# Performance work log

Hardware: AMD Instinct MI355X
Metric: run time of the kernel (lower is better)

## Reference

```python
"""Hybrid decoder trunk: DEPTH layers, each with a gated parallel token-mixing sub-layer and a squared-ReLU MLP sub-layer.

Inputs:
  x         (BATCH, SEQ, D_MODEL) float32   residual stream
  mem       (BATCH, MEM_LEN, D_MODEL) float32  fixed memory tokens
  positions (BATCH, SEQ) int32              absolute token positions (rotary)
  + per-layer learned parameters stacked on a leading DEPTH axis.
Output: (BATCH, SEQ, D_MODEL) residual stream after DEPTH layers.

Per layer:
  h = RMSNorm(x)
  [q/k/v diff | MLA q-latent | MLA kv-latent + rope key | cross q | gate logits] = h @ W_in
  y_diff = DiffAttn(...) @ W_diff_o      (causal differential attention, 8 heads)
  y_mla  = MLA(...)      @ W_mla_o       (causal multi-head latent attention, 8 heads)
  y_mem  = CrossAttn(mem)@ W_cross_o     (4 heads into 256 memory tokens)
  x = x + (sig(g_diff)*y_diff + sig(g_mla)*y_mla + sig(g_mem)*y_mem) @ W_out
  x = x + relu(RMSNorm(x) @ W1)^2 @ W2
"""
import math
import jax, jax.numpy as jnp
from jax import lax
import numpy as np

D_MODEL = 1024
BATCH = 32
SEQ = 2048
DEPTH = 4

MEM_LEN = 256
ROPE_THETA = 10000.0
EPS = 1e-6
Q_BLOCK = 128
MAX_POS_OFFSET = 4096

DIFF_HEADS = 8
DIFF_HEAD_DIM = 64
DIFF_V_DIM = 2 * DIFF_HEAD_DIM
DIFF_QK_W = DIFF_HEADS * 2 * DIFF_HEAD_DIM
DIFF_V_W = DIFF_HEADS * DIFF_V_DIM

MLA_HEADS = 8
MLA_Q_LORA = 384
MLA_KV_LORA = 256
MLA_NOPE_DIM = 64
MLA_ROPE_DIM = 32
MLA_V_DIM = 64
MLA_QK_DIM = MLA_NOPE_DIM + MLA_ROPE_DIM
MLA_V_W = MLA_HEADS * MLA_V_DIM

CROSS_HEADS = 4
CROSS_HEAD_DIM = 128
CROSS_W = CROSS_HEADS * CROSS_HEAD_DIM

N_BRANCHES = 3
D_FF = 4 * D_MODEL

IN_SIZES = (DIFF_QK_W, DIFF_QK_W, DIFF_V_W, MLA_Q_LORA, MLA_KV_LORA + MLA_ROPE_DIM, CROSS_W, N_BRANCHES * D_MODEL)
IN_WIDTH = sum(IN_SIZES)


def rmsnorm(x, gain):
    xf = x.astype(jnp.float32)
    y = xf * lax.rsqrt(jnp.mean(xf * xf, axis=-1, keepdims=True) + EPS)
    return (y * gain.astype(jnp.float32)).astype(x.dtype)


def rotary_tables(positions, dim):
    inv_freq = ROPE_THETA ** (-jnp.arange(0, dim, 2, dtype=jnp.float32) / dim)
    ang = positions.astype(jnp.float32)[..., None] * inv_freq
    return jnp.cos(ang), jnp.sin(ang)


def rotary(x, cos, sin):
    xf = x.astype(jnp.float32)
    x1, x2 = jnp.split(xf, 2, axis=-1)
    return jnp.concatenate([x1 * cos - x2 * sin, x2 * cos + x1 * sin], axis=-1).astype(x.dtype)


def causal_block_attention(q, k, v, scale):
    """q,k: (B,S,H,M,Dk) with M softmax maps per head; v: (B,S,H,Dv).
    Returns (B,S,H,M,Dv): for each map m, softmax_causal(q_m k_m^T) v.
    Queries are swept in blocks of Q_BLOCK rows."""
    B, S, H, M, Dk = q.shape
    nb = S // Q_BLOCK
    qb = q.reshape(B, nb, Q_BLOCK, H, M, Dk).transpose(1, 0, 2, 3, 4, 5)
    key_pos = jnp.arange(S)

    def one_block(args):
        q_blk, blk = args
        s = jnp.einsum('bqhmd,bkhmd->bhmqk', q_blk, k).astype(jnp.float32) * scale
        q_pos = blk * Q_BLOCK + jnp.arange(Q_BLOCK)
        mask = key_pos[None, :] <= q_pos[:, None]
        s = jnp.where(mask, s, -jnp.inf)
        p = jax.nn.softmax(s, axis=-1).astype(v.dtype)
        return jnp.einsum('bhmqk,bkhd->bqhmd', p, v)

    out = lax.map(one_block, (qb, jnp.arange(nb)))
    return out.transpose(1, 0, 2, 3, 4, 5).reshape(B, S, H, M, v.shape[-1])


def diff_attention(q, k, v, q_gain, k_gain, lam_vecs, out_gain, cos, sin, layer_idx):
    B, S, _ = q.shape
    q = q.reshape(B, S, DIFF_HEADS, 2, DIFF_HEAD_DIM)
    k = k.reshape(B, S, DIFF_HEADS, 2, DIFF_HEAD_DIM)
    v = v.reshape(B, S, DIFF_HEADS, DIFF_V_DIM)
    c, s_ = cos[:, :, None, None, :], sin[:, :, None, None, :]
    q = rotary(rmsnorm(q, q_gain), c, s_)
    k = rotary(rmsnorm(k, k_gain), c, s_)
    o = causal_block_attention(q, k, v, DIFF_HEAD_DIM ** -0.5)
    lam_init = 0.8 - 0.6 * math.exp(-0.3 * layer_idx)
    lv = lam_vecs.astype(jnp.float32)
    lam = jnp.exp(jnp.sum(lv[0] * lv[1])) - jnp.exp(jnp.sum(lv[2] * lv[3])) + lam_init
    o = o[:, :, :, 0, :] - lam.astype(o.dtype) * o[:, :, :, 1, :]
    o = rmsnorm(o, out_gain) * (1.0 - lam_init)
    return o.reshape(B, S, DIFF_V_W)


def latent_attention(c_q, c_kv_kr, qa_gain, w_qb, kva_gain, w_kvb, q_gain, k_gain, cos, sin):
    B, S, _ = c_q.shape
    q = (rmsnorm(c_q, qa_gain) @ w_qb).reshape(B, S, MLA_HEADS, MLA_QK_DIM)
    q_nope, q_rope = jnp.split(q, [MLA_NOPE_DIM], axis=-1)
    q_rope = rotary(q_rope, cos[:, :, None, :], sin[:, :, None, :])
    c_kv, k_rope = jnp.split(c_kv_kr, [MLA_KV_LORA], axis=-1)
    kv = (rmsnorm(c_kv, kva_gain) @ w_kvb).reshape(B, S, MLA_HEADS, MLA_NOPE_DIM + MLA_V_DIM)
    k_nope, v = jnp.split(kv, [MLA_NOPE_DIM], axis=-1)
    k_rope = rotary(k_rope, cos, sin)
    k_rope = jnp.broadcast_to(k_rope[:, :, None, :], (B, S, MLA_HEADS, MLA_ROPE_DIM))
    q = rmsnorm(jnp.concatenate([q_nope, q_rope], axis=-1), q_gain)
    k = rmsnorm(jnp.concatenate([k_nope, k_rope], axis=-1), k_gain)
    o = causal_block_attention(q[:, :, :, None, :], k[:, :, :, None, :], v, MLA_QK_DIM ** -0.5)
    return o.reshape(B, S, MLA_V_W)


def memory_cross_attention(q, mem_n, w_mem_kv, q_gain, k_gain):
    B, S, _ = q.shape
    q = rmsnorm(q.reshape(B, S, CROSS_HEADS, CROSS_HEAD_DIM), q_gain)
    kv = (mem_n @ w_mem_kv).reshape(B, mem_n.shape[1], 2, CROSS_HEADS, CROSS_HEAD_DIM)
    k = rmsnorm(kv[:, :, 0], k_gain)
    v = kv[:, :, 1]
    s = jnp.einsum('bshd,bmhd->bhsm', q, k).astype(jnp.float32) * (CROSS_HEAD_DIM ** -0.5)
    p = jax.nn.softmax(s, axis=-1).astype(v.dtype)
    o = jnp.einsum('bhsm,bmhd->bshd', p, v)
    return o.reshape(B, S, CROSS_W)


def setup_inputs(seed: int = 0) -> dict:
    key = jax.random.key(seed)
    ks = iter(jax.random.split(key, 40))
    L = DEPTH

    def nrm(shape, fan_in, scale=1.0):
        return jax.random.normal(next(ks), shape, jnp.float32) * (scale * fan_in ** -0.5)

    def gain(shape):
        return 1.0 + 0.02 * jax.random.normal(next(ks), shape, jnp.float32)

    res_scale = (2 * DEPTH) ** -0.5
    x = jax.random.normal(next(ks), (BATCH, SEQ, D_MODEL), jnp.float32)
    mem = jax.random.normal(next(ks), (BATCH, MEM_LEN, D_MODEL), jnp.float32)
    offset = jax.random.randint(next(ks), (BATCH, 1), 0, MAX_POS_OFFSET, dtype=jnp.int32)
    positions = (offset + jnp.arange(SEQ, dtype=jnp.int32)[None, :]).astype(jnp.int32)
    return {
        "x": x,
        "mem": mem,
        "positions": positions,
        "g_mix": gain((L, D_MODEL)),
        "w_in": nrm((L, D_MODEL, IN_WIDTH), D_MODEL),
        "b_gate": 0.01 * jax.random.normal(next(ks), (L, N_BRANCHES * D_MODEL), jnp.float32),
        "diff_q_gain": gain((L, DIFF_HEAD_DIM)),
        "diff_k_gain": gain((L, DIFF_HEAD_DIM)),
        "diff_lambda": 0.1 * jax.random.normal(next(ks), (L, 4, DIFF_HEAD_DIM), jnp.float32),
        "diff_out_gain": gain((L, DIFF_V_DIM)),
        "w_diff_o": nrm((L, DIFF_V_W, D_MODEL), DIFF_V_W),
        "mla_qa_gain": gain((L, MLA_Q_LORA)),
        "w_mla_qb": nrm((L, MLA_Q_LORA, MLA_HEADS * MLA_QK_DIM), MLA_Q_LORA),
        "mla_kva_gain": gain((L, MLA_KV_LORA)),
        "w_mla_kvb": nrm((L, MLA_KV_LORA, MLA_HEADS * (MLA_NOPE_DIM + MLA_V_DIM)), MLA_KV_LORA),
        "mla_q_gain": gain((L, MLA_QK_DIM)),
        "mla_k_gain": gain((L, MLA_QK_DIM)),
        "w_mla_o": nrm((L, MLA_V_W, D_MODEL), MLA_V_W),
        "mem_gain": gain((L, D_MODEL)),
        "w_mem_kv": nrm((L, D_MODEL, 2 * CROSS_W), D_MODEL),
        "cross_q_gain": gain((L, CROSS_HEAD_DIM)),
        "cross_k_gain": gain((L, CROSS_HEAD_DIM)),
        "w_cross_o": nrm((L, CROSS_W, D_MODEL), CROSS_W),
        "w_out": nrm((L, D_MODEL, D_MODEL), D_MODEL, res_scale),
        "g_mlp": gain((L, D_MODEL)),
        "w_mlp1": nrm((L, D_MODEL, D_FF), D_MODEL),
        "w_mlp2": nrm((L, D_FF, D_MODEL), D_FF, res_scale),
    }


def reference(x, mem, positions, g_mix, w_in, b_gate, diff_q_gain, diff_k_gain, diff_lambda,
              diff_out_gain, w_diff_o, mla_qa_gain, w_mla_qb, mla_kva_gain, w_mla_kvb,
              mla_q_gain, mla_k_gain, w_mla_o, mem_gain, w_mem_kv, cross_q_gain, cross_k_gain,
              w_cross_o, w_out, g_mlp, w_mlp1, w_mlp2):
    B, S, D = x.shape
    cos_d, sin_d = rotary_tables(positions, DIFF_HEAD_DIM)
    cos_r, sin_r = rotary_tables(positions, MLA_ROPE_DIM)
    split_idx = np.cumsum(IN_SIZES)[:-1].tolist()

    for l in range(DEPTH):
        h = rmsnorm(x, g_mix[l])
        dq, dk, dv, c_q, c_kv_kr, xq, gate_logits = jnp.split(h @ w_in[l], split_idx, axis=-1)

        y_diff = diff_attention(dq, dk, dv, diff_q_gain[l], diff_k_gain[l], diff_lambda[l],
                                diff_out_gain[l], cos_d, sin_d, l) @ w_diff_o[l]
        y_mla = latent_attention(c_q, c_kv_kr, mla_qa_gain[l], w_mla_qb[l], mla_kva_gain[l],
                                 w_mla_kvb[l], mla_q_gain[l], mla_k_gain[l], cos_r, sin_r) @ w_mla_o[l]
        mem_n = rmsnorm(mem, mem_gain[l])
        y_mem = memory_cross_attention(xq, mem_n, w_mem_kv[l], cross_q_gain[l], cross_k_gain[l]) @ w_cross_o[l]

        gates = jax.nn.sigmoid((gate_logits + b_gate[l]).reshape(B, S, N_BRANCHES, D))
        merged = gates[:, :, 0] * y_diff + gates[:, :, 1] * y_mla + gates[:, :, 2] * y_mem
        x = x + merged @ w_out[l]

        u = rmsnorm(x, g_mlp[l]) @ w_mlp1[l]
        x = x + jnp.square(jax.nn.relu(u)) @ w_mlp2[l]
    return x
```

## Files before the change

kernel.hip:

```cpp
#include <hip/hip_runtime.h>
#include <hip/hip_cooperative_groups.h>
#include <stdint.h>
#include <stdio.h>
namespace cg = cooperative_groups;

typedef unsigned short bf16_t;
using bf16x8 = __attribute__((ext_vector_type(8))) short;
using f32x16 = __attribute__((ext_vector_type(16))) float;
typedef unsigned u4 __attribute__((ext_vector_type(4)));
typedef unsigned u2 __attribute__((ext_vector_type(2)));
typedef float f4 __attribute__((ext_vector_type(4)));
#define DI __device__ __forceinline__
#define MFMA(a, b, c) __builtin_amdgcn_mfma_f32_32x32x16_bf16((a), (b), (c), 0, 0, 0)

constexpr int T = 65536, DM = 1024, NB = 32, SEQ = 2048, NL = 4, MEML = 256, MEMR = NB * MEML;
constexpr int NTHR = 512;
constexpr int DUP_K = -1;
constexpr float EPSV = 1e-6f;
constexpr int WIN_N = 7424;
constexpr int WIN_GATE0 = 4352;

constexpr size_t MiB = 1024ull * 1024ull;
constexpr size_t OFF_XB = 0;
constexpr size_t OFF_QD = OFF_XB + 128 * MiB;
constexpr size_t OFF_KD = OFF_QD + 128 * MiB;
constexpr size_t OFF_VDT = OFF_KD + 128 * MiB;
constexpr size_t OFF_CQ = OFF_VDT + 128 * MiB;
constexpr size_t OFF_CKV = OFF_CQ + 48 * MiB;
constexpr size_t OFF_KR = OFF_CKV + 32 * MiB;
constexpr size_t OFF_XQ = OFF_KR + 8 * MiB;
constexpr size_t OFF_QM = OFF_XQ + 64 * MiB;
constexpr size_t OFF_KM = OFF_QM + 96 * MiB;
constexpr size_t OFF_VMT = OFF_KM + 96 * MiB;
constexpr size_t OFF_MEMB = OFF_VMT + 64 * MiB;
constexpr size_t OFF_KC = OFF_MEMB + 16 * MiB;
constexpr size_t OFF_VCT = OFF_KC + 8 * MiB;
constexpr size_t OFF_SSQX = OFF_VCT + 8 * MiB;
constexpr size_t OFF_SSQCQ = OFF_SSQX + 2 * MiB;
constexpr size_t OFF_SSQCKV = OFF_SSQCQ + 1 * MiB;
constexpr size_t OFF_SSQMEM = OFF_SSQCKV + 1 * MiB;
constexpr size_t OFF_W = OFF_SSQMEM + 1 * MiB;
constexpr size_t OFF_U = OFF_QD;
constexpr size_t W_IN = 0;
constexpr size_t W_MEM = W_IN + (size_t)WIN_N * 1024;
constexpr size_t W_QB = W_MEM + 1024 * 1024;
constexpr size_t W_KVB = W_QB + 1024 * 384;
constexpr size_t W_DO = W_KVB + 1024 * 256;
constexpr size_t W_MO = W_DO + 1024 * 1024;
constexpr size_t W_CO = W_MO + 1024 * 768;
constexpr size_t W_OUT = W_CO + 1024 * 512;
constexpr size_t W_1 = W_OUT + 1024 * 1024;
constexpr size_t W_2 = W_1 + 4096 * 1024;
constexpr size_t W_END = W_2 + 4096 * 1024;
constexpr size_t WS_NEED = OFF_W + W_END * 2;

constexpr int LDS_ROW = 144;
constexpr int CS_LD = 132;
constexpr int CS_BYTES = 256 * CS_LD * 4;
constexpr int RS_OFF = 2 * 512 * LDS_ROW;
constexpr int LDS_BYTES = RS_OFF + 1024;

__constant__ float INVF64[32] = {1.000000000e+00f,7.498942614e-01f,5.623413324e-01f,4.216965139e-01f,3.162277639e-01f,2.371373773e-01f,1.778279394e-01f,1.333521307e-01f,1.000000015e-01f,7.498941571e-02f,5.623413250e-02f,4.216965288e-02f,3.162277490e-02f,2.371373773e-02f,1.778279431e-02f,1.333521493e-02f,9.999999776e-03f,7.498941850e-03f,5.623413250e-03f,4.216964822e-03f,3.162277630e-03f,2.371373586e-03f,1.778279431e-03f,1.333521446e-03f,1.000000047e-03f,7.498942432e-04f,5.623413017e-04f,4.216965172e-04f,3.162277571e-04f,2.371373703e-04f,1.778279402e-04f,1.333521504e-04f};
__constant__ float INVF32[16] = {1.000000000e+00f,5.623413324e-01f,3.162277639e-01f,1.778279394e-01f,1.000000015e-01f,5.623413250e-02f,3.162277490e-02f,1.778279431e-02f,9.999999776e-03f,5.623413250e-03f,3.162277630e-03f,1.778279431e-03f,1.000000047e-03f,5.623413017e-04f,3.162277571e-04f,1.778279402e-04f};

struct Params {
  const float* in[27];
  float* out;
  char* ws;
  int ph_lo, ph_hi;
  int dupk, per;
};

typedef __bf16 bf2_t __attribute__((ext_vector_type(2)));
typedef float fl2_t __attribute__((ext_vector_type(2)));
DI unsigned pack2(float a, float b) { fl2_t f = {a, b}; bf2_t r = __builtin_convertvector(f, bf2_t); return __builtin_bit_cast(unsigned, r); }
DI u4 pack8(const float* v) { u4 u; u.x = pack2(v[0], v[1]); u.y = pack2(v[2], v[3]); u.z = pack2(v[4], v[5]); u.w = pack2(v[6], v[7]); return u; }
DI int ltid() { int t = threadIdx.x; asm volatile("" : "+v"(t)); return t; }
DI int crow(int i, int h) { return (i & 3) + 8 * (i >> 2) + 4 * h; }
DI void rot_cs(int pos, float invf, float& c, float& s) {
  const float ang = (float)pos * invf;
  const float n = rintf(ang * 0.15915494309189535f);
  float r = fmaf(-n, 6.28318548202514648f, ang);
  r = fmaf(-n, -1.74845553146815e-07f, r);
  const float rf = r * 0.15915494309189535f;
  c = __builtin_amdgcn_cosf(rf);
  s = __builtin_amdgcn_sinf(rf);
}
DI void load8(const float* Cs, int r, int q, float* v) {
  const f4 a = *(const f4*)(Cs + r * CS_LD + q * 8);
  const f4 b = *(const f4*)(Cs + r * CS_LD + q * 8 + 4);
  v[0] = a.x; v[1] = a.y; v[2] = a.z; v[3] = a.w; v[4] = b.x; v[5] = b.y; v[6] = b.z; v[7] = b.w;
}

template <int MI, int NI, int WGN, bool FDB>
DI void gemm_mainloop(const bf16_t* __restrict__ A, int lda, const bf16_t* __restrict__ B, int ldb, int K, f32x16 (&acc)[MI][NI], char* smem) {
  constexpr int BM = (8 / WGN) * MI * 32, BN = WGN * NI * 32;
  constexpr int ASZ = BM * 64, STAGE = (BM + BN) * 64;
  constexpr int NGA = BM / 128, NGB = BN / 128, NLD = NGA + NGB;
  static_assert(4 * STAGE <= RS_OFF, "ring");
  const int tid = ltid(), lane = tid & 63, wave = tid >> 6, l31 = lane & 31, h = lane >> 5;
  const int wu = __builtin_amdgcn_readfirstlane(wave);
  const int wm = wave / WGN, wn = wave % WGN;
  const int lrow = lane >> 2, lchk = (lane & 3) ^ ((lane >> 4) & 3);
  const bf16_t* ga = A + (size_t)(wu * NGA * 16 + lrow) * lda + lchk * 8;
  const bf16_t* gb = B + (size_t)(wu * NGB * 16 + lrow) * ldb + lchk * 8;
#pragma unroll
  for (int mi = 0; mi < MI; ++mi)
#pragma unroll
    for (int ni = 0; ni < NI; ++ni)
#pragma unroll
      for (int i = 0; i < 16; ++i) acc[mi][ni][i] = 0.f;
  auto issue = [&](int j) {
    char* st = smem + (j & 3) * STAGE;
    const int k0 = j * 32;
#pragma unroll
    for (int i = 0; i < NGA; ++i)
      __builtin_amdgcn_global_load_lds((const unsigned*)(ga + (size_t)(i * 16) * lda + k0), (unsigned*)(st + (wu * NGA + i) * 1024), 16, 0, 0);
#pragma unroll
    for (int i = 0; i < NGB; ++i)
      __builtin_amdgcn_global_load_lds((const unsigned*)(gb + (size_t)(i * 16) * ldb + k0), (unsigned*)(st + ASZ + (wu * NGB + i) * 1024), 16, 0, 0);
  };
  asm volatile("s_waitcnt vmcnt(0)" ::: "memory");
  __syncthreads();
  const int nk = K >> 5;
  issue(0); issue(1);
  const int sw = (l31 >> 2) & 3;
  const int oa = (wm * MI * 32 + l31) * 64, ob = ASZ + (wn * NI * 32 + l31) * 64;
  const int c0 = ((0 + h) ^ sw) * 16, c1 = ((2 + h) ^ sw) * 16;
#pragma unroll 1
  for (int j = 0; j < nk; j += 2) {
    asm volatile("s_waitcnt vmcnt(0)" ::: "memory");
    asm volatile("s_waitcnt lgkmcnt(0)" ::: "memory");
    __builtin_amdgcn_s_barrier();
    const char* s0 = smem + (j & 3) * STAGE;
    const char* s1 = smem + ((j + 1) & 3) * STAGE;
    bf16x8 fa[2][MI], fb[2][NI];
#pragma unroll
    for (int mi = 0; mi < MI; ++mi) fa[0][mi] = *(const bf16x8*)(s0 + oa + mi * 2048 + c0);
#pragma unroll
    for (int ni = 0; ni < NI; ++ni) fb[0][ni] = *(const bf16x8*)(s0 + ob + ni * 2048 + c0);
#pragma unroll
    for (int g = 0; g < 4; ++g) {
      if (g < 3) {
        const char* sn = ((g + 1) >> 1) ? s1 : s0;
        const int cn = ((g + 1) & 1) ? c1 : c0;
#pragma unroll
        for (int mi = 0; mi < MI; ++mi) fa[(g + 1) & 1][mi] = *(const bf16x8*)(sn + oa + mi * 2048 + cn);
#pragma unroll
        for (int ni = 0; ni < NI; ++ni) fb[(g + 1) & 1][ni] = *(const bf16x8*)(sn + ob + ni * 2048 + cn);
      }
      __builtin_amdgcn_sched_barrier(0);
#pragma unroll
      for (int mi = 0; mi < MI; ++mi)
#pragma unroll
        for (int ni = 0; ni < NI; ++ni) acc[mi][ni] = MFMA(fa[g & 1][mi], fb[g & 1][ni], acc[mi][ni]);
      __builtin_amdgcn_sched_barrier(0);
      if (g == 0 && j + 2 < nk) issue(j + 2);
      if (g == 1 && j + 3 < nk) issue(j + 3);
    }
  }
  asm volatile("s_waitcnt lgkmcnt(0)" ::: "memory");
  __builtin_amdgcn_s_barrier();
}

DI void fill_rs(float* rs, const float* ssq, int nparts, int pstride, int row0, float invK) {
  const int t = ltid();
  if (t < 256) {
    float r = 1.f;
    if (ssq) {
      float s = 0.f;
      for (int p = 0; p < nparts; ++p) s += ssq[(size_t)p * pstride + row0 + t];
      r = rsqrtf(s * invK + EPSV);
    }
    rs[t] = r;
  }
}

enum { EP_HEADROT = 0, EP_VT, EP_PLAIN, EP_KROPE, EP_NORM128, EP_QB, EP_KVB, EP_RES, EP_MLP1 };

struct Tile {
  int epi, row0, cb;
  bf16_t* dst; int ldd;
  const float* gain;
  float* ssq_out;
  const float* xsrc;
};

DI void map_regular(int it, int bid, int NCB, int& rb, int& CB) {
  const int xcd = bid & 7, slot = bid >> 3;
  const int c = xcd * NCB + it;
  const int cgrp = c >> 5, rgrp = c & 31;
  rb = rgrp * 8 + (slot >> 2);
  CB = cgrp * 4 + (slot & 3);
}

template <int DK, int DV, int NM, bool CAUSAL>
DI void attn_block(const bf16_t* __restrict__ Q, int ldq, const bf16_t* __restrict__ Kg, int ldk, const bf16_t* __restrict__ Vt, int ldv,
                   int nkt, int q0, bf16_t* O, int ldo, float sc, float lam, const float* og, float omul, char* smem) {
  constexpr int KW = NM * DK, KS = (KW + 8) * 2, KCH = KW / 8;
  constexpr int KBYTES = 64 * KS, VBYTES = DV * LDS_ROW, STAGE = KBYTES + VBYTES;
  constexpr int NKC = 64 * KCH, NKL = (NKC + NTHR - 1) / NTHR;
  constexpr int NVC = DV * 8, NVL = NVC / NTHR;
  static_assert(NVC % NTHR == 0, "v chunks");
  static_assert(2 * STAGE <= CS_BYTES, "lds");
  constexpr int NKC16 = DK / 16, NDVB = DV / 32;
  const int tid = ltid(), lane = tid & 63, wave = tid >> 6, h = lane >> 5, l31 = lane & 31;
  const int wq = (NM == 2) ? (wave & 3) : wave;
  const int mymap = (NM == 2) ? (wave >> 2) : 0;
  const int q0w = q0 + wq * 32;

  bf16x8 qf[NKC16];
  {
    const bf16_t* qp = Q + (size_t)(wq * 32 + l31) * ldq + mymap * DK + h * 8;
#pragma unroll
    for (int kc = 0; kc < NKC16; ++kc) qf[kc] = *(const bf16x8*)(qp + kc * 16);
  }
  f32x16 o[NDVB];
#pragma unroll
  for (int d = 0; d < NDVB; ++d)
#pragma unroll
    for (int i = 0; i < 16; ++i) o[d][i] = 0.f;
  float m_run = -INFINITY, l_run = 0.f;

  u4 rk[NKL], rv[NVL];
  auto gload = [&](int kt) {
#pragma unroll
    for (int i = 0; i < NKL; ++i) {
      const int c = tid + i * NTHR;
      if (NKC % NTHR == 0 || c < NKC) {
        const int r = c / KCH, cc = c % KCH;
        rk[i] = *(const u4*)(Kg + (size_t)(kt * 64 + r) * ldk + cc * 8);
      }
    }
#pragma unroll
    for (int i = 0; i < NVL; ++i) {
      const int c = tid + i * NTHR;
      const int r = c >> 3, cc = c & 7;
      rv[i] = *(const u4*)(Vt + (size_t)r * ldv + kt * 64 + cc * 8);
    }
  };
  auto swrite = [&](int s) {
    char* base = smem + s * STAGE;
#pragma unroll
    for (int i = 0; i < NKL; ++i) {
      const int c = tid + i * NTHR;
      if (NKC % NTHR == 0 || c < NKC) {
        const int r = c / KCH, cc = c % KCH;
        *(u4*)(base + r * KS + cc * 16) = rk[i];
      }
    }
#pragma unroll
    for (int i = 0; i < NVL; ++i) {
      const int c = tid + i * NTHR;
      const int r = c >> 3, cc = c & 7;
      *(u4*)(base + KBYTES + r * LDS_ROW + cc * 16) = rv[i];
    }
  };

  __syncthreads();
  gload(0);
  swrite(0);
  __syncthreads();
  for (int kt = 0; kt < nkt; ++kt) {
    const bool more = (kt + 1 < nkt);
    if (more) gload(kt + 1);
    const bool skip = CAUSAL && (kt * 64 > q0w + 31);
    if (!skip) {
      const char* base = smem + (kt & 1) * STAGE;
      f32x16 s[2];
#pragma unroll
      for (int sb = 0; sb < 2; ++sb) {
#pragma unroll
        for (int i = 0; i < 16; ++i) s[sb][i] = 0.f;
        const char* pk = base + (sb * 32 + l31) * KS + (mymap * DK + h * 8) * 2;
#pragma unroll
        for (int kc = 0; kc < NKC16; ++kc) {
          const bf16x8 a = *(const bf16x8*)(pk + kc * 32);
          s[sb] = MFMA(a, qf[kc], s[sb]);
        }
      }
      const bool need_mask = CAUSAL && (kt * 64 + 63 > q0w);
      float mx = -INFINITY;
#pragma unroll
      for (int sb = 0; sb < 2; ++sb)
#pragma unroll
        for (int i = 0; i < 16; ++i) {
          float v = s[sb][i];
          if (need_mask) {
            const int key = kt * 64 + sb * 32 + crow(i, h);
            if (key > q0w + l31) v = -INFINITY;
            s[sb][i] = v;
          }
          mx = fmaxf(mx, v);
        }
      mx = fmaxf(mx, __shfl_xor(mx, 32));
      const float m_new = fmaxf(m_run, mx);
      if (__any(m_new > m_run)) {
        const float alpha = __builtin_amdgcn_exp2f((m_run - m_new) * sc);
        l_run *= alpha;
#pragma unroll
        for (int d = 0; d < NDVB; ++d)
#pragma unroll
          for (int i = 0; i < 16; ++i) o[d][i] *= alpha;
      }
      m_run = m_new;
      const float mb = -m_new * sc;
      float ls = 0.f;
#pragma unroll
      for (int sb = 0; sb < 2; ++sb)
#pragma unroll
        for (int i = 0; i < 16; ++i) {
          const float p = __builtin_amdgcn_exp2f(fmaf(s[sb][i], sc, mb));
          s[sb][i] = p;
          ls += p;
        }
// ... 178 lines not shown
  auto prefetch = [&](int pass_) {
    const int row_ = t.row0 + rsub + 32 * pass_;
    if (t.epi == EP_HEADROT || t.epi == EP_KROPE || t.epi == EP_QB) pre_pos = pos[row_];
    if (t.epi == EP_RES) {
      const float* xs = t.xsrc + (size_t)row_ * 1024 + t.cb * 128 + q * 8;
      pre_a = *(const f4*)xs; pre_b = *(const f4*)(xs + 4);
    }
    if (t.epi == EP_KVB && q >= 8 && q < 12) {
      const float* kr = (const float*)(p.ws + OFF_KR) + (size_t)row_ * 32 + (q - 8) * 8;
      pre_a = *(const f4*)kr; pre_b = *(const f4*)(kr + 4);
    }
  };
  prefetch(0);
#pragma unroll 2
  for (int pass = 0; pass < 8; ++pass) {
    const int r = rsub + 32 * pass;
    const int row = t.row0 + r;
    const int ps = pre_pos;
    const f4 ca = pre_a, cb4 = pre_b;
    if (pass < 7) prefetch(pass + 1);
    float v[8];
    load8(Cs, r, q, v);
    const float rsv = rs[r];
#pragma unroll
    for (int e = 0; e < 8; ++e) v[e] *= rsv;
    switch (t.epi) {
      case EP_HEADROT: {
        float ss = 0.f;
#pragma unroll
        for (int e = 0; e < 8; ++e) ss += v[e] * v[e];
        ss += __shfl_xor(ss, 1); ss += __shfl_xor(ss, 2); ss += __shfl_xor(ss, 4);
        const float rn = rsqrtf(ss * (1.f / 64) + EPSV);
        const int pp = q & 7; const bool first = pp < 4; const int i0 = (pp & 3) * 8;
        float ov[8];
#pragma unroll
        for (int e = 0; e < 8; ++e) {
          const float y = v[e] * rn * g8[e];
          const float yp = __shfl_xor(y, 4);
          float c, s; rot_cs(ps, INVF64[i0 + e], c, s);
          ov[e] = first ? (y * c - yp * s) : (y * c + yp * s);
        }
        *(u4*)(t.dst + (size_t)row * t.ldd + t.cb * 128 + q * 8) = pack8(ov);
      } break;
      case EP_PLAIN: {
        float ss = 0.f;
#pragma unroll
        for (int e = 0; e < 8; ++e) ss += v[e] * v[e];
        ss += __shfl_xor(ss, 1); ss += __shfl_xor(ss, 2); ss += __shfl_xor(ss, 4); ss += __shfl_xor(ss, 8);
        *(u4*)(t.dst + (size_t)row * t.ldd + t.cb * 128 + q * 8) = pack8(v);
        if (q == 0) t.ssq_out[row] = ss;
      } break;
      case EP_KROPE: {
        const bool first = (q & 2) == 0; const int i0 = (q & 1) * 8;
        float ov[8];
#pragma unroll
        for (int e = 0; e < 8; ++e) {
          const float yp = __shfl_xor(v[e], 2);
          float c, s; rot_cs(ps, INVF32[i0 + e], c, s);
          ov[e] = first ? (v[e] * c - yp * s) : (v[e] * c + yp * s);
        }
        if (q < 4) {
          float* kr = (float*)(p.ws + OFF_KR) + (size_t)row * 32 + q * 8;
          *(f4*)kr = f4{ov[0], ov[1], ov[2], ov[3]};
          *(f4*)(kr + 4) = f4{ov[4], ov[5], ov[6], ov[7]};
        }
      } break;
      case EP_NORM128: {
        float ss = 0.f;
#pragma unroll
        for (int e = 0; e < 8; ++e) ss += v[e] * v[e];
        ss += __shfl_xor(ss, 1); ss += __shfl_xor(ss, 2); ss += __shfl_xor(ss, 4); ss += __shfl_xor(ss, 8);
        const float rn = rsqrtf(ss * (1.f / 128) + EPSV);
#pragma unroll
        for (int e = 0; e < 8; ++e) v[e] *= rn * g8[e];
        *(u4*)(t.dst + (size_t)row * t.ldd + t.cb * 128 + q * 8) = pack8(v);
      } break;
      case EP_QB: {
        const bool isr = (q >= 8 && q < 12);
        const bool first = (q & 2) == 0; const int i0 = (q & 1) * 8;
        float ss = 0.f;
#pragma unroll
        for (int e = 0; e < 8; ++e) {
          const float yp = __shfl_xor(v[e], 2);
          float c, s; rot_cs(ps, INVF32[i0 + e], c, s);
          const float rv = first ? (v[e] * c - yp * s) : (v[e] * c + yp * s);
          v[e] = isr ? rv : v[e];
          ss += v[e] * v[e];
        }
        ss += __shfl_xor(ss, 1); ss += __shfl_xor(ss, 2); ss += __shfl_xor(ss, 4); ss += __shfl_xor(ss, 8);
        const float rn = rsqrtf(ss * (1.f / 96) + EPSV);
        if (q < 12) {
#pragma unroll
          for (int e = 0; e < 8; ++e) v[e] *= rn * g8[e];
          *(u4*)(t.dst + (size_t)row * 768 + t.cb * 96 + q * 8) = pack8(v);
        }
      } break;
      case EP_KVB: {
        if (q >= 8) {
          if (q < 12) {
            const f4 a = ca, b = cb4;
            v[0] = a.x; v[1] = a.y; v[2] = a.z; v[3] = a.w; v[4] = b.x; v[5] = b.y; v[6] = b.z; v[7] = b.w;
          } else {
#pragma unroll
            for (int e = 0; e < 8; ++e) v[e] = 0.f;
          }
        }
        float ss = 0.f;
#pragma unroll
        for (int e = 0; e < 8; ++e) ss += v[e] * v[e];
        ss += __shfl_xor(ss, 1); ss += __shfl_xor(ss, 2); ss += __shfl_xor(ss, 4); ss += __shfl_xor(ss, 8);
        const float rn = rsqrtf(ss * (1.f / 96) + EPSV);
        if (q < 12) {
#pragma unroll
          for (int e = 0; e < 8; ++e) v[e] *= rn * g8[e];
          *(u4*)(t.dst + (size_t)row * 768 + t.cb * 96 + q * 8) = pack8(v);
        }
      } break;
      case EP_RES: {
        const f4 a = ca, b = cb4;
        v[0] += a.x; v[1] += a.y; v[2] += a.z; v[3] += a.w; v[4] += b.x; v[5] += b.y; v[6] += b.z; v[7] += b.w;
        float ss = 0.f;
#pragma unroll
        for (int e = 0; e < 8; ++e) ss += v[e] * v[e];
        ss += __shfl_xor(ss, 1); ss += __shfl_xor(ss, 2); ss += __shfl_xor(ss, 4); ss += __shfl_xor(ss, 8);
        float* xo = p.out + (size_t)row * 1024 + t.cb * 128 + q * 8;
        *(f4*)xo = f4{v[0], v[1], v[2], v[3]};
        *(f4*)(xo + 4) = f4{v[4], v[5], v[6], v[7]};
        *(u4*)(t.dst + (size_t)row * 1024 + t.cb * 128 + q * 8) = pack8(v);
        if (q == 0) t.ssq_out[row] = ss;
      } break;
      case EP_MLP1: {
#pragma unroll
        for (int e = 0; e < 8; ++e) { const float u = fmaxf(v[e], 0.f); v[e] = u * u; }
        *(u4*)(t.dst + (size_t)row * t.ldd + t.cb * 128 + q * 8) = pack8(v);
      } break;
      default: break;
    }
  }
  if (t.epi == EP_KVB) {
    bf16_t* VMT = (bf16_t*)(p.ws + OFF_VMT);
    const int c = tid >> 3, r8 = tid & 7;
    const int b = t.row0 >> 11, s0 = t.row0 & 2047;
    bf16_t* d = VMT + ((size_t)(b * 512 + t.cb * 64 + c)) * SEQ + s0 + r8 * 32;
#pragma unroll
    for (int j = 0; j < 4; ++j) {
      float v[8];
#pragma unroll
      for (int e = 0; e < 8; ++e) { const int r = r8 * 32 + j * 8 + e; v[e] = Cs[r * CS_LD + 64 + c] * rs[r]; }
      *(u4*)(d + j * 8) = pack8(v);
    }
  }
}

__global__ void __launch_bounds__(NTHR) mega_fwd(Params p) {
  __shared__ __attribute__((aligned(16))) char smem[LDS_BYTES];
  cg::grid_group grid = cg::this_grid();
  const int G = gridDim.x, bid = blockIdx.x;
  for (int ph = p.ph_lo; ph < p.ph_hi; ++ph) {
      char* ws = p.ws; asm volatile("" : "+s"(ws));
    bf16_t* XB = (bf16_t*)(ws + OFF_XB);   bf16_t* QD = (bf16_t*)(ws + OFF_QD);   bf16_t* KD = (bf16_t*)(ws + OFF_KD);
    bf16_t* VDT = (bf16_t*)(ws + OFF_VDT); bf16_t* CQ = (bf16_t*)(ws + OFF_CQ);   bf16_t* CKV = (bf16_t*)(ws + OFF_CKV);
    bf16_t* XQ = (bf16_t*)(ws + OFF_XQ);   bf16_t* QM = (bf16_t*)(ws + OFF_QM);   bf16_t* KM = (bf16_t*)(ws + OFF_KM);
    bf16_t* VMT = (bf16_t*)(ws + OFF_VMT); bf16_t* MEMB = (bf16_t*)(ws + OFF_MEMB); bf16_t* KC = (bf16_t*)(ws + OFF_KC);
    bf16_t* VCT = (bf16_t*)(ws + OFF_VCT); bf16_t* W = (bf16_t*)(ws + OFF_W);     bf16_t* U = (bf16_t*)(ws + OFF_U);
    bf16_t* MERGED = KD;
    float* SSQX = (float*)(ws + OFF_SSQX); float* SSQCQ = (float*)(ws + OFF_SSQCQ); float* SSQCKV = (float*)(ws + OFF_SSQCKV);
    float* SSQMEM = (float*)(ws + OFF_SSQMEM);

    if (ph == 0) {
      phase_init(p);
      prep_range(p, 0, 0, 5152, smem);
    } else {
      const int l = (ph - 1) / p.per, kr = (ph - 1) % p.per;
      const int k = (kr > p.dupk) ? kr - (p.per - 7) : kr;
#ifndef NO_GEMM
      if (k == 0 || k == 1 || k == 4 || k == 5 || k == 6) {
        int nits = 0, total = 0;
        if (k == 0) { nits = 18; total = 4480; if (l > 0) prep_range(p, l, 4128, 5152, smem); }
        else if (k == 1) { nits = 8; total = 2048; }
        else if (k == 4) { nits = 4; total = 1024; }
        else if (k == 5) { nits = 16; total = 4096; if (l + 1 < NL) prep_range(p, l + 1, 0, 3104, smem); }
        else { nits = 4; total = 1024; if (l + 1 < NL) prep_range(p, l + 1, 3104, 4128, smem); }
        const bool xmap = (G == 256);
        if (!xmap) nits = (total + G - 1) / G;
#pragma unroll 1
        for (int it = 0; it < nits; ++it) {
          int list = 0, rb = -1, CB = 0;
          if (xmap) {
            if (k == 0) {
              if (it < 16) map_regular(it, bid, 16, rb, CB);
              else if (it == 16) { rb = bid; CB = 16; }
              else if (bid < 128) { list = 1; rb = bid >> 2; CB = bid & 3; }
            } else if (k == 1) { list = it >> 2; map_regular(it & 3, bid, 4, rb, CB); }
            else if (k == 5) map_regular(it, bid, 16, rb, CB);
            else map_regular(it, bid, 4, rb, CB);
          } else {
            const int li = it * G + bid;
            if (li < total) {
              if (k == 0) { if (li < 4352) { rb = li / 17; CB = li % 17; } else { list = 1; rb = (li - 4352) >> 2; CB = (li - 4352) & 3; } }
              else if (k == 1) { list = li >> 10; rb = (li & 1023) >> 2; CB = li & 3; }
              else if (k == 5) { rb = li >> 4; CB = li & 15; }
              else { rb = li >> 2; CB = li & 3; }
            }
          }
          if (rb < 0) continue;
          const int row0 = rb * 256;
          const bf16_t* Ap; const bf16_t* Bp; int lda, Kd;
          const float* ssq = nullptr; int nparts = 0, pstride = T; float invK = 0.f;
          if (k == 0) {
            if (list == 0) { Ap = XB + (size_t)row0 * 1024; lda = 1024; Bp = W + W_IN + (size_t)CB * 256 * 1024; Kd = 1024; ssq = SSQX; nparts = 8; invK = 1.f / 1024; }
            else           { Ap = MEMB + (size_t)row0 * 1024; lda = 1024; Bp = W + W_MEM + (size_t)CB * 256 * 1024; Kd = 1024; ssq = SSQMEM; nparts = 1; pstride = 0; invK = 1.f / 1024; }
          } else if (k == 1) {
            if (list == 0) { Ap = CQ + (size_t)row0 * 384; lda = 384; Bp = W + W_QB + (size_t)CB * 256 * 384; Kd = 384; ssq = SSQCQ; nparts = 3; invK = 1.f / 384; }
            else           { Ap = CKV + (size_t)row0 * 256; lda = 256; Bp = W + W_KVB + (size_t)CB * 256 * 256; Kd = 256; ssq = SSQCKV; nparts = 2; invK = 1.f / 256; }
          } else if (k == 4) { Ap = MERGED + (size_t)row0 * 1024; lda = 1024; Bp = W + W_OUT + (size_t)CB * 256 * 1024; Kd = 1024; }
          else if (k == 5)   { Ap = XB + (size_t)row0 * 1024; lda = 1024; Bp = W + W_1 + (size_t)CB * 256 * 1024; Kd = 1024; ssq = SSQX; nparts = 8; invK = 1.f / 1024; }
          else               { Ap = U + (size_t)row0 * 4096; lda = 4096; Bp = W + W_2 + (size_t)CB * 256 * 4096; Kd = 4096; }
          f32x16 acc[4][2];
          gemm_mainloop<4, 2, 4, true>(Ap, lda, Bp, Kd, Kd, acc, smem);
          float* Cs = (float*)smem;
#pragma unroll 1
          for (int half = 0; half < 2; ++half) {
            if (half) __syncthreads();
            {
              const int tq = ltid(); const int lane = tq & 63, wave = tq >> 6, wm = wave >> 2, wn = wave & 3, h = lane >> 5;
              if ((wn >> 1) == half) {
#pragma unroll
                for (int mi = 0; mi < 4; ++mi)
#pragma unroll
                  for (int ni = 0; ni < 2; ++ni)
#pragma unroll
                    for (int i = 0; i < 16; ++i)
                      Cs[(wm * 128 + mi * 32 + crow(i, h)) * CS_LD + (wn & 1) * 64 + ni * 32 + (lane & 31)] = acc[mi][ni][i];
              }
            }
            if (half == 0) fill_rs((float*)(smem + RS_OFF), ssq, nparts, pstride, row0, invK);
            __syncthreads();
            const int cb = CB * 2 + half;
            Tile t;
            t.row0 = row0; t.cb = cb; t.epi = EP_PLAIN;
            t.dst = nullptr; t.ldd = 0; t.gain = nullptr; t.ssq_out = nullptr; t.xsrc = nullptr;
            if (k == 0) {
              if (list == 0) {
                if (cb < 8)       { t.epi = EP_HEADROT; t.cb = cb; t.dst = QD; t.ldd = 1024; t.gain = p.in[6] + l * 64; }
                else if (cb < 16) { t.epi = EP_HEADROT; t.cb = cb - 8; t.dst = KD; t.ldd = 1024; t.gain = p.in[7] + l * 64; }
                else if (cb < 24) { t.epi = EP_VT; t.cb = cb - 16; const int b = row0 >> 11, s0 = row0 & 2047; t.dst = VDT + ((size_t)(b * 1024 + (cb - 16) * 128)) * SEQ + s0; t.ldd = SEQ; }
                else if (cb < 27) { t.epi = EP_PLAIN; t.cb = cb - 24; t.dst = CQ; t.ldd = 384; t.ssq_out = SSQCQ + (size_t)(cb - 24) * T; }
                else if (cb < 29) { t.epi = EP_PLAIN; t.cb = cb - 27; t.dst = CKV; t.ldd = 256; t.ssq_out = SSQCKV + (size_t)(cb - 27) * T; }
                else if (cb == 29) { t.epi = EP_KROPE; t.cb = 0; }
                else              { t.epi = EP_NORM128; t.cb = cb - 30; t.dst = XQ; t.ldd = 512; t.gain = p.in[20] + l * 128; }
              } else {
                if (cb < 4) { t.epi = EP_NORM128; t.cb = cb; t.dst = KC; t.ldd = 512; t.gain = p.in[21] + l * 128; }
                else        { t.epi = EP_VT; t.cb = cb - 4; t.dst = VCT + ((size_t)(rb * 512 + (cb - 4) * 128)) * MEML; t.ldd = MEML; }
              }
            } else if (k == 1) {
              if (list == 0) { t.epi = EP_QB; t.dst = QM; t.gain = p.in[15] + l * 96; }
              else           { t.epi = EP_KVB; t.dst = KM; t.gain = p.in[16] + l * 96; }
            } else if (k == 4) { t.epi = EP_RES; t.dst = XB; t.xsrc = (l == 0) ? p.in[0] : p.out; t.ssq_out = SSQX + (size_t)cb * T; }
            else if (k == 5)   { t.epi = EP_MLP1; t.dst = U; t.ldd = 4096; }
            else               { t.epi = EP_RES; t.dst = XB; t.xsrc = p.out; t.ssq_out = SSQX + (size_t)cb * T; }
            run_epilogue(p, t, smem);
          }
        }
      } else
#endif
#ifndef NO_ATT
      if (k == 2) {
        float lam;
        const float lam_init = 0.8f - 0.6f * expf(-0.3f * (float)l);
        {
          const int lane = ltid() & 63;
          const float* lv = p.in[8] + l * 256;
          float sa = lv[lane] * lv[64 + lane], sb = lv[128 + lane] * lv[192 + lane];
#pragma unroll
          for (int m = 32; m >= 1; m >>= 1) { sa += __shfl_xor(sa, m); sb += __shfl_xor(sb, m); }
          lam = expf(sa) - expf(sb) + lam_init;
        }
        const float L2E = 1.4426950408889634f;
#pragma unroll 1
        for (int it = 0; it < ((G == 256) ? 16 : (4096 + G - 1) / G); ++it) {
          int w;
          if (G == 256) {
            const int xcd = bid & 7, slot = bid >> 3;
            if (it < 8)       w = ((it * 32 + (slot >> 3) * 8 + xcd) << 3) + (slot & 7);
            else if (it < 12) w = 2048 + ((((it - 8) * 64 + (slot >> 2) * 8 + xcd) << 2) + (slot & 3));
            else              w = 3072 + ((((it - 12) * 32 + (slot >> 3) * 8 + xcd) << 3) + (slot & 7));
          } else { w = it * G + bid; if (w >= 4096) continue; }
#ifndef NO_A1
          if (w < 2048) {
            const int bh = w >> 3, j = w & 7, b = bh >> 3, hh = bh & 7;
#pragma unroll 1
            for (int half = 0; half < 2; ++half) {
              const int qb = half ? j : 15 - j;
              const int q0 = qb * 128;
              bf16_t* Qp = QD + ((size_t)(b * SEQ + q0)) * 1024 + hh * 128;
              attn_block<64, 128, 2, true>(Qp, 1024, KD + (size_t)b * SEQ * 1024 + hh * 128, 1024, VDT + ((size_t)(b * 1024 + hh * 128)) * SEQ, SEQ,
                                            (q0 + 128) >> 6, q0, Qp, 1024, 0.125f * L2E, lam, p.in[9] + l * 128, 1.f - lam_init, smem);
            }
          } else
#endif
#ifndef NO_A2
          if (w < 3072) {
            const int wj = w - 2048; const int bh = wj >> 2, j = wj & 3, b = bh >> 3, hh = bh & 7;
#pragma unroll 1
            for (int half = 0; half < 2; ++half) {
              const int qb = half ? j : 7 - j;
              const int q0 = qb * 256;
              bf16_t* Qp = QM + ((size_t)(b * SEQ + q0)) * 768 + hh * 96;
              attn_block<96, 64, 1, true>(Qp, 768, KM + (size_t)b * SEQ * 768 + hh * 96, 768, VMT + ((size_t)(b * 512 + hh * 64)) * SEQ, SEQ,
                                           (q0 + 256) >> 6, q0, Qp, 768, 0.10206207261596575f * L2E, 0.f, nullptr, 1.f, smem);
            }
          } else
#endif
#ifndef NO_A3
          {
            const int wj = w - 3072; const int bh = wj >> 3, qb = wj & 7, b = bh >> 2, hh = bh & 3;
            const int q0 = qb * 256;
            bf16_t* Qp = XQ + ((size_t)(b * SEQ + q0)) * 512 + hh * 128;
            attn_block<128, 128, 1, false>(Qp, 512, KC + (size_t)b * MEML * 512 + hh * 128, 512, VCT + ((size_t)(b * 512 + hh * 128)) * MEML, MEML,
                                            4, q0, Qp, 512, 0.08838834764831845f * L2E, 0.f, nullptr, 1.f, smem);
          }
#endif
          {}
        }
      } else
#endif
#ifndef NO_D
      if (k == 3) {
        float* Cs = (float*)smem;
        float* rs = (float*)(smem + RS_OFF);
#pragma unroll 1
        for (int it = 0; it < ((G == 256) ? 8 : (2048 + G - 1) / G); ++it) {
          int rb, cb;
          if (G == 256) map_regular(it, bid, 8, rb, cb);
          else { const int li = it * G + bid; if (li >= 2048) continue; rb = li >> 3; cb = li & 7; }
          const int tidd = ltid(); const int lane = tidd & 63, wave = tidd >> 6, wm = wave >> 1, wn = wave & 1, h = lane >> 5;
          const int row0 = rb * 256, col0 = cb * 128;
          __syncthreads();
          fill_rs(rs, SSQX, 8, T, row0, 1.f / 1024);
          f32x16 acc[2][2];
          unsigned gp[2][2][8], mp[2][2][8];
#pragma unroll
          for (int mi = 0; mi < 2; ++mi)
#pragma unroll
            for (int ni = 0; ni < 2; ++ni)
#pragma unroll
              for (int i = 0; i < 8; ++i) mp[mi][ni][i] = 0u;
#pragma unroll 1
          for (int st = 0; st < 6; ++st) {
            const int br = st >> 1, half = st & 1;
            const bf16_t* Ab; const bf16_t* Bb; int Kb;
            if (half == 0)    { Ab = XB + (size_t)row0 * 1024; Bb = W + W_IN + (size_t)(WIN_GATE0 + br * 1024 + col0) * 1024; Kb = 1024; }
            else if (br == 0) { Ab = QD + (size_t)row0 * 1024; Bb = W + W_DO + (size_t)col0 * 1024; Kb = 1024; }
            else if (br == 1) { Ab = QM + (size_t)row0 * 768;  Bb = W + W_MO + (size_t)col0 * 768;  Kb = 768; }
            else              { Ab = XQ + (size_t)row0 * 512;  Bb = W + W_CO + (size_t)col0 * 512;  Kb = 512; }
            gemm_mainloop<2, 2, 2, false>(Ab, Kb, Bb, Kb, Kb, acc, smem);
            if (half == 0) {
              const float* bg = p.in[5] + (size_t)l * 3072 + br * 1024 + col0 + wn * 64 + (lane & 31);
              const float bgv0 = bg[0], bgv1 = bg[32];
#pragma unroll
              for (int mi = 0; mi < 2; ++mi) {
                float rsv[16];
#pragma unroll
                for (int i = 0; i < 16; ++i) rsv[i] = rs[wm * 64 + mi * 32 + crow(i, h)];
#pragma unroll
                for (int ni = 0; ni < 2; ++ni) {
                  const float bgv = ni ? bgv1 : bgv0;
#pragma unroll
                  for (int i = 0; i < 16; i += 2) {
                    const float z0 = acc[mi][ni][i] * rsv[i] + bgv;
                    const float z1 = acc[mi][ni][i + 1] * rsv[i + 1] + bgv;
                    gp[mi][ni][i >> 1] = pack2(1.f / (1.f + __expf(-z0)), 1.f / (1.f + __expf(-z1)));
                  }
                }
                __builtin_amdgcn_sched_barrier(0);
              }
            } else {
#pragma unroll
              for (int mi = 0; mi < 2; ++mi)
#pragma unroll
                for (int ni = 0; ni < 2; ++ni)
#pragma unroll
                  for (int i = 0; i < 16; i += 2) {
                    const unsigned g2 = gp[mi][ni][i >> 1], m2 = mp[mi][ni][i >> 1];
                    const float m0 = __uint_as_float(m2 << 16) + __uint_as_float(g2 << 16) * acc[mi][ni][i];
                    const float m1 = __uint_as_float(m2 & 0xffff0000u) + __uint_as_float(g2 & 0xffff0000u) * acc[mi][ni][i + 1];
                    mp[mi][ni][i >> 1] = pack2(m0, m1);
                  }
            }
          }
#pragma unroll
          for (int mi = 0; mi < 2; ++mi)
#pragma unroll
            for (int ni = 0; ni < 2; ++ni)
#pragma unroll
              for (int i = 0; i < 16; ++i) {
                const unsigned m2 = mp[mi][ni][i >> 1];
                Cs[(wm * 64 + mi * 32 + crow(i, h)) * CS_LD + wn * 64 + ni * 32 + (lane & 31)] = __uint_as_float((i & 1) ? (m2 & 0xffff0000u) : (m2 << 16));
              }
          __syncthreads();
          const int q = tidd & 15, rsub = tidd >> 4;
#pragma unroll 1
          for (int pass = 0; pass < 8; ++pass) {
            const int r = rsub + 32 * pass;
            float v[8];
            load8(Cs, r, q, v);
            *(u4*)(MERGED + (size_t)(row0 + r) * 1024 + col0 + q * 8) = pack8(v);
          }
        }
      }
#endif
      {}
    }
    if (ph + 1 < p.ph_hi) grid.sync();
  }
}

extern "C" void kernel_launch(void* const* d_in, const int* in_sizes, int n_in, void* d_out, int out_size, void* d_ws, size_t ws_size, hipStream_t stream) {
  static int grid_blocks = 0;
  if (grid_blocks == 0) {
    if (n_in != 27 || ws_size < WS_NEED) { fprintf(stderr, "kernel_launch: unexpected inputs (n_in %d) or workspace (%zu < %zu)\n", n_in, ws_size, (size_t)WS_NEED); grid_blocks = -1; return; }
    int dev = 0, cus = 0, per_cu = 0;
    hipGetDevice(&dev);
    hipDeviceGetAttribute(&cus, hipDeviceAttributeMultiprocessorCount, dev);
    hipOccupancyMaxActiveBlocksPerMultiprocessor(&per_cu, mega_fwd, NTHR, 0);
    if (per_cu < 1) per_cu = 1;
    if (per_cu > 1) per_cu = 1;
    grid_blocks = cus * per_cu;
  }
  if (grid_blocks < 0) return;
  Params p{};
  for (int i = 0; i < 27; ++i) p.in[i] = (const float*)d_in[i];
  p.out = (float*)d_out;
  p.ws = (char*)d_ws;
  p.ph_lo = 0;
  p.dupk = (DUP_K >= 0) ? DUP_K : 100;
  p.per = (DUP_K >= 0) ? 8 : 7;
  p.ph_hi = 1 + NL * p.per;
  void* args[] = {&p};
  hipError_t e = hipLaunchCooperativeKernel((void*)mega_fwd, dim3(grid_blocks), dim3(NTHR), args, 0, stream);
  if (e != hipSuccess) fprintf(stderr, "cooperative launch failed: %s (grid %d)\n", hipGetErrorString(e), grid_blocks);
}
```

Baseline: 22.32 ms.

## Replace grid.sync with custom atomic barrier and prefetch across chained GEMM segments

Measured after the change: 22.27 ms. About the same (-0.2%).

```diff
diff --git a/kernel.hip b/kernel.hip
--- a/kernel.hip
+++ b/kernel.hip
@@ -52,7 +52,8 @@
 constexpr size_t W_1 = W_OUT + 1024 * 1024;
 constexpr size_t W_2 = W_1 + 4096 * 1024;
 constexpr size_t W_END = W_2 + 4096 * 1024;
-constexpr size_t WS_NEED = OFF_W + W_END * 2;
+constexpr size_t OFF_BAR = ((OFF_W + W_END * 2 + 255) / 256) * 256;
+constexpr size_t WS_NEED = OFF_BAR + 256;
 
 constexpr int LDS_ROW = 144;
 constexpr int CS_LD = 132;
@@ -93,7 +94,8 @@
 }
 
 template <int MI, int NI, int WGN, bool FDB>
-DI void gemm_mainloop(const bf16_t* __restrict__ A, int lda, const bf16_t* __restrict__ B, int ldb, int K, f32x16 (&acc)[MI][NI], char* smem) {
+DI void gemm_mainloop(const bf16_t* __restrict__ A, int lda, const bf16_t* __restrict__ B, int ldb, int K, f32x16 (&acc)[MI][NI], char* smem,
+                      int& gj, bool first, const bf16_t* __restrict__ An, const bf16_t* __restrict__ Bn, int ldn) {
   constexpr int BM = (8 / WGN) * MI * 32, BN = WGN * NI * 32;
   constexpr int ASZ = BM * 64, STAGE = (BM + BN) * 64;
   constexpr int NGA = BM / 128, NGB = BN / 128, NLD = NGA + NGB;
@@ -104,6 +106,9 @@
   const int lrow = lane >> 2, lchk = (lane & 3) ^ ((lane >> 4) & 3);
   const bf16_t* ga = A + (size_t)(wu * NGA * 16 + lrow) * lda + lchk * 8;
   const bf16_t* gb = B + (size_t)(wu * NGB * 16 + lrow) * ldb + lchk * 8;
+  const bf16_t* gan = An + (size_t)(wu * NGA * 16 + lrow) * ldn + lchk * 8;
+  const bf16_t* gbn = Bn + (size_t)(wu * NGB * 16 + lrow) * ldn + lchk * 8;
+  const int gj0 = gj;
 #pragma unroll
   for (int mi = 0; mi < MI; ++mi)
 #pragma unroll
@@ -111,7 +116,7 @@
 #pragma unroll
       for (int i = 0; i < 16; ++i) acc[mi][ni][i] = 0.f;
   auto issue = [&](int j) {
-    char* st = smem + (j & 3) * STAGE;
+    char* st = smem + ((gj0 + j) & 3) * STAGE;
     const int k0 = j * 32;
 #pragma unroll
     for (int i = 0; i < NGA; ++i)
@@ -120,10 +125,21 @@
     for (int i = 0; i < NGB; ++i)
       __builtin_amdgcn_global_load_lds((const unsigned*)(gb + (size_t)(i * 16) * ldb + k0), (unsigned*)(st + ASZ + (wu * NGB + i) * 1024), 16, 0, 0);
   };
-  asm volatile("s_waitcnt vmcnt(0)" ::: "memory");
-  __syncthreads();
   const int nk = K >> 5;
-  issue(0); issue(1);
+  auto issue_next = [&](int u) {
+    char* st = smem + ((gj0 + nk + u) & 3) * STAGE;
+#pragma unroll
+    for (int i = 0; i < NGA; ++i)
+      __builtin_amdgcn_global_load_lds((const unsigned*)(gan + (size_t)(i * 16) * ldn + u * 32), (unsigned*)(st + (wu * NGA + i) * 1024), 16, 0, 0);
+#pragma unroll
+    for (int i = 0; i < NGB; ++i)
+      __builtin_amdgcn_global_load_lds((const unsigned*)(gbn + (size_t)(i * 16) * ldn + u * 32), (unsigned*)(st + ASZ + (wu * NGB + i) * 1024), 16, 0, 0);
+  };
+  if (first) {
+    asm volatile("s_waitcnt vmcnt(0)" ::: "memory");
+    __syncthreads();
+    issue(0); issue(1);
+  }
   const int sw = (l31 >> 2) & 3;
   const int oa = (wm * MI * 32 + l31) * 64, ob = ASZ + (wn * NI * 32 + l31) * 64;
   const int c0 = ((0 + h) ^ sw) * 16, c1 = ((2 + h) ^ sw) * 16;
@@ -132,8 +148,8 @@
     asm volatile("s_waitcnt vmcnt(0)" ::: "memory");
     asm volatile("s_waitcnt lgkmcnt(0)" ::: "memory");
     __builtin_amdgcn_s_barrier();
-    const char* s0 = smem + (j & 3) * STAGE;
-    const char* s1 = smem + ((j + 1) & 3) * STAGE;
+    const char* s0 = smem + ((gj0 + j) & 3) * STAGE;
+    const char* s1 = smem + ((gj0 + j + 1) & 3) * STAGE;
     bf16x8 fa[2][MI], fb[2][NI];
 #pragma unroll
     for (int mi = 0; mi < MI; ++mi) fa[0][mi] = *(const bf16x8*)(s0 + oa + mi * 2048 + c0);
@@ -155,12 +171,15 @@
 #pragma unroll
         for (int ni = 0; ni < NI; ++ni) acc[mi][ni] = MFMA(fa[g & 1][mi], fb[g & 1][ni], acc[mi][ni]);
       __builtin_amdgcn_sched_barrier(0);
-      if (g == 0 && j + 2 < nk) issue(j + 2);
-      if (g == 1 && j + 3 < nk) issue(j + 3);
-    }
-  }
-  asm volatile("s_waitcnt lgkmcnt(0)" ::: "memory");
-  __builtin_amdgcn_s_barrier();
+      if (g == 0) { if (j + 2 < nk) issue(j + 2); else if (An) issue_next(0); }
+      if (g == 1) { if (j + 3 < nk) issue(j + 3); else if (An) issue_next(1); }
+    }
+  }
+  gj = gj0 + nk;
+  if (!An) {
+    asm volatile("s_waitcnt lgkmcnt(0)" ::: "memory");
+    __builtin_amdgcn_s_barrier();
+  }
 }
 
 DI void fill_rs(float* rs, const float* ssq, int nparts, int pstride, int row0, float invK) {
@@ -645,10 +664,23 @@
   }
 }
 
+DI void grid_barrier(unsigned* cnt, unsigned target) {
+  __syncthreads();
+  if (ltid() == 0) {
+    __threadfence();
+    __hip_atomic_fetch_add(cnt, 1u, __ATOMIC_RELAXED, __HIP_MEMORY_SCOPE_AGENT);
+    int spins = 0;
+    while (__hip_atomic_load(cnt, __ATOMIC_RELAXED, __HIP_MEMORY_SCOPE_AGENT) < target && spins < (1 << 24)) { __builtin_amdgcn_s_sleep(2); ++spins; }
+    __threadfence();
+  }
+  __syncthreads();
+}
+
 __global__ void __launch_bounds__(NTHR) mega_fwd(Params p) {
   __shared__ __attribute__((aligned(16))) char smem[LDS_BYTES];
   cg::grid_group grid = cg::this_grid();
   const int G = gridDim.x, bid = blockIdx.x;
+  unsigned nsync = 0;
   for (int ph = p.ph_lo; ph < p.ph_hi; ++ph) {
       char* ws = p.ws; asm volatile("" : "+s"(ws));
     bf16_t* XB = (bf16_t*)(ws + OFF_XB);   bf16_t* QD = (bf16_t*)(ws + OFF_QD);   bf16_t* KD = (bf16_t*)(ws + OFF_KD);
@@ -710,7 +742,8 @@
           else if (k == 5)   { Ap = XB + (size_t)row0 * 1024; lda = 1024; Bp = W + W_1 + (size_t)CB * 256 * 1024; Kd = 1024; ssq = SSQX; nparts = 8; invK = 1.f / 1024; }
           else               { Ap = U + (size_t)row0 * 4096; lda = 4096; Bp = W + W_2 + (size_t)CB * 256 * 4096; Kd = 4096; }
           f32x16 acc[4][2];
-          gemm_mainloop<4, 2, 4, true>(Ap, lda, Bp, Kd, Kd, acc, smem);
+          int gj = 0;
+          gemm_mainloop<4, 2, 4, true>(Ap, lda, Bp, Kd, Kd, acc, smem, gj, true, nullptr, nullptr, 0);
           float* Cs = (float*)smem;
 #pragma unroll 1
           for (int half = 0; half < 2; ++half) {
@@ -839,15 +872,22 @@
             for (int ni = 0; ni < 2; ++ni)
 #pragma unroll
               for (int i = 0; i < 8; ++i) mp[mi][ni][i] = 0u;
+          int gj = 0;
+          auto seg = [&](int st_, const bf16_t*& Ab_, const bf16_t*& Bb_, int& Kb_) {
+            const int br_ = st_ >> 1, half_ = st_ & 1;
+            if (half_ == 0)    { Ab_ = XB + (size_t)row0 * 1024; Bb_ = W + W_IN + (size_t)(WIN_GATE0 + br_ * 1024 + col0) * 1024; Kb_ = 1024; }
+            else if (br_ == 0) { Ab_ = QD + (size_t)row0 * 1024; Bb_ = W + W_DO + (size_t)col0 * 1024; Kb_ = 1024; }
+            else if (br_ == 1) { Ab_ = QM + (size_t)row0 * 768;  Bb_ = W + W_MO + (size_t)col0 * 768;  Kb_ = 768; }
+            else               { Ab_ = XQ + (size_t)row0 * 512;  Bb_ = W + W_CO + (size_t)col0 * 512;  Kb_ = 512; }
+          };
 #pragma unroll 1
           for (int st = 0; st < 6; ++st) {
             const int br = st >> 1, half = st & 1;
             const bf16_t* Ab; const bf16_t* Bb; int Kb;
-            if (half == 0)    { Ab = XB + (size_t)row0 * 1024; Bb = W + W_IN + (size_t)(WIN_GATE0 + br * 1024 + col0) * 1024; Kb = 1024; }
-            else if (br == 0) { Ab = QD + (size_t)row0 * 1024; Bb = W + W_DO + (size_t)col0 * 1024; Kb = 1024; }
-            else if (br == 1) { Ab = QM + (size_t)row0 * 768;  Bb = W + W_MO + (size_t)col0 * 768;  Kb = 768; }
-            else              { Ab = XQ + (size_t)row0 * 512;  Bb = W + W_CO + (size_t)col0 * 512;  Kb = 512; }
-            gemm_mainloop<2, 2, 2, false>(Ab, Kb, Bb, Kb, Kb, acc, smem);
+            const bf16_t* An = nullptr; const bf16_t* Bn = nullptr; int Kn = 0;
+            seg(st, Ab, Bb, Kb);
+            if (st < 5) seg(st + 1, An, Bn, Kn);
+            gemm_mainloop<2, 2, 2, false>(Ab, Kb, Bb, Kb, Kb, acc, smem, gj, st == 0, An, Bn, Kn);
             if (half == 0) {
               const float* bg = p.in[5] + (size_t)l * 3072 + br * 1024 + col0 + wn * 64 + (lane & 31);
               const float bgv0 = bg[0], bgv1 = bg[32];
@@ -905,7 +945,10 @@
 #endif
       {}
     }
-    if (ph + 1 < p.ph_hi) grid.sync();
+    if (ph + 1 < p.ph_hi) {
+      if (ph == p.ph_lo) grid.sync();
+      else { ++nsync; grid_barrier((unsigned*)(p.ws + OFF_BAR), nsync * (unsigned)G); }
+    }
   }
 }
 
@@ -930,6 +973,7 @@
   p.dupk = (DUP_K >= 0) ? DUP_K : 100;
   p.per = (DUP_K >= 0) ? 8 : 7;
   p.ph_hi = 1 + NL * p.per;
+  if (hipMemsetAsync((char*)d_ws + OFF_BAR, 0, 256, stream) != hipSuccess) { fprintf(stderr, "kernel_launch: memset of the barrier word failed\n"); return; }
   void* args[] = {&p};
   hipError_t e = hipLaunchCooperativeKernel((void*)mega_fwd, dim3(grid_blocks), dim3(NTHR), args, 0, stream);
   if (e != hipSuccess) fprintf(stderr, "cooperative launch failed: %s (grid %d)\n", hipGetErrorString(e), grid_blocks);
```
